# Optimization experiments

Measured on AMD Instinct MI355X. Metric: run time of the kernel, lower is better.

Reference implementation:

```python
"""Hybrid decoder block (Hymba-style parallel head groups) with two token mixers.

Per layer:
  x -> RMSNorm -> ONE combined input projection whose columns are partitioned into
     [ LRU branch (1024) | LRU gate branch (1024) | q (16x64) | k (2x64) | v (2x64) ]
     * RG-LRU group (Griffin recurrent block): causal depthwise conv (width 4) on the
       LRU branch, block-diagonal recurrence / input gates (16 blocks of 64),
       h_t = a_t*h_{t-1} + sqrt(1-a_t^2)*(i_t*x_t), a_t = sigmoid(L)^(8 r_t),
       multiplied by gelu(gate branch).
     * sliding-window GQA group (window 128, NoPE) with learned per-head sinks,
       evaluated in banded 128-query blocks against the current + previous key block.
     each group's output -> its own RMSNorm (learned gain) -> concat (2048) -> ONE output projection
  residual add
  x -> RMSNorm -> squared-ReLU MLP (4*D_MODEL) -> residual add
final RMSNorm.

Inputs: x (BATCH, SEQ, D_MODEL) float32 plus per-layer parameters stacked on a
leading DEPTH axis. Output: (BATCH, SEQ, D_MODEL).
"""
import math
import jax, jax.numpy as jnp
from jax import lax

D_MODEL = 1024
BATCH = 8
SEQ = 2048
DEPTH = 1

LRU_WIDTH = D_MODEL
LRU_BLOCKS = 16
LRU_BLOCK_W = LRU_WIDTH // LRU_BLOCKS
CONV_WIDTH = 4
LRU_C = 8.0
HEAD_DIM = 64
N_Q_HEADS = 16
N_KV_HEADS = 2
GQA_GROUP = N_Q_HEADS // N_KV_HEADS
ATTN_WIDTH = N_Q_HEADS * HEAD_DIM
KV_WIDTH = N_KV_HEADS * HEAD_DIM
WINDOW = 128
BLOCK = 128
IN_WIDTH = 2 * LRU_WIDTH + ATTN_WIDTH + 2 * KV_WIDTH
MIX_WIDTH = LRU_WIDTH + ATTN_WIDTH
D_FF = 4 * D_MODEL
EPS = 1e-6
NEG_INF = -1e30


def rmsnorm(x, g):
    x32 = x.astype(jnp.float32)
    y = x32 * lax.rsqrt(jnp.mean(x32 * x32, axis=-1, keepdims=True) + EPS)
    return (y * g.astype(jnp.float32)).astype(x.dtype)


def causal_depthwise_conv(x, w, b):
    t = x.shape[1]
    xp = jnp.pad(x, ((0, 0), (CONV_WIDTH - 1, 0), (0, 0)))
    y = sum(w[k] * xp[:, k:k + t] for k in range(CONV_WIDTH))
    return y + b


def rg_lru(x, w_a, b_a, w_x, b_x, lam):
    bsz, t, _ = x.shape
    xb = x.reshape(bsz, t, LRU_BLOCKS, LRU_BLOCK_W)
    gate_r = jax.nn.sigmoid(jnp.einsum('btnc,ncd->btnd', xb, w_a).reshape(bsz, t, LRU_WIDTH) + b_a)
    gate_i = jax.nn.sigmoid(jnp.einsum('btnc,ncd->btnd', xb, w_x).reshape(bsz, t, LRU_WIDTH) + b_x)
    r32 = gate_r.astype(jnp.float32)
    log_a = -LRU_C * r32 * jax.nn.softplus(-lam.astype(jnp.float32))
    a = jnp.exp(log_a)
    mult = jnp.sqrt(-jnp.expm1(2.0 * log_a))
    bterm = mult * (gate_i * x).astype(jnp.float32)

    def combine(lhs, rhs):
        a_l, b_l = lhs
        a_r, b_r = rhs
        return a_l * a_r, a_r * b_l + b_r

    _, h = lax.associative_scan(combine, (a, bterm), axis=1)
    return h.astype(x.dtype)


def sliding_window_sink_attention(q, k, v, sinks):
    bsz, t, _ = q.shape
    nb = t // BLOCK
    qb = q.reshape(bsz, nb, BLOCK, N_KV_HEADS, GQA_GROUP, HEAD_DIM)
    kb = k.reshape(bsz, nb, BLOCK, N_KV_HEADS, HEAD_DIM)
    vb = v.reshape(bsz, nb, BLOCK, N_KV_HEADS, HEAD_DIM)
    zero_blk = jnp.zeros_like(kb[:, :1])
    kp = jnp.concatenate([zero_blk, kb], axis=1)
    vp = jnp.concatenate([zero_blk, vb], axis=1)
    kwin = jnp.concatenate([kp[:, :-1], kp[:, 1:]], axis=2)
    vwin = jnp.concatenate([vp[:, :-1], vp[:, 1:]], axis=2)

    scale = 1.0 / math.sqrt(HEAD_DIM)
    scores = jnp.einsum('bnqhgd,bnkhd->bnhgqk', qb, kwin).astype(jnp.float32) * scale
    blk = jnp.arange(nb)[:, None, None]
    qpos = blk * BLOCK + jnp.arange(BLOCK)[None, :, None]
    kpos = (blk - 1) * BLOCK + jnp.arange(2 * BLOCK)[None, None, :]
    mask = (kpos <= qpos) & (kpos > qpos - WINDOW) & (kpos >= 0)
    scores = jnp.where(mask[None, :, None, None], scores, NEG_INF)

    sink = sinks.astype(jnp.float32).reshape(1, 1, N_KV_HEADS, GQA_GROUP, 1, 1)
    m = jnp.maximum(jnp.max(scores, axis=-1, keepdims=True), sink)
    p = jnp.exp(scores - m)
    denom = jnp.sum(p, axis=-1, keepdims=True) + jnp.exp(sink - m)
    probs = (p / denom).astype(v.dtype)
    out = jnp.einsum('bnhgqk,bnkhd->bnqhgd', probs, vwin)
    return out.reshape(bsz, t, ATTN_WIDTH)


def setup_inputs(seed: int = 0) -> dict:
    key = jax.random.key(seed)
    ks = jax.random.split(key, 24)
    f32 = jnp.float32

    def nrm(k, shape, scale):
        return jax.random.normal(k, shape, f32) * scale

    def gain(k, n):
        return jnp.ones((DEPTH, n), f32) + 0.02 * jax.random.normal(k, (DEPTH, n), f32)

    x = jax.random.normal(ks[0], (BATCH, SEQ, D_MODEL), f32)
    base = jax.random.uniform(ks[9], (DEPTH, LRU_WIDTH), f32, minval=0.9, maxval=0.999)
    s = base ** (1.0 / LRU_C)
    lru_lambda = jnp.log(s) - jnp.log1p(-s)
    return {
        "x": x,
        "norm_mix_g": gain(ks[1], D_MODEL),
        "w_in": nrm(ks[2], (DEPTH, D_MODEL, IN_WIDTH), D_MODEL ** -0.5),
        "conv_w": nrm(ks[3], (DEPTH, CONV_WIDTH, LRU_WIDTH), CONV_WIDTH ** -0.5),
        "conv_b": nrm(ks[4], (DEPTH, LRU_WIDTH), 0.02),
        "w_gate_a": nrm(ks[5], (DEPTH, LRU_BLOCKS, LRU_BLOCK_W, LRU_BLOCK_W), LRU_BLOCK_W ** -0.5),
        "b_gate_a": nrm(ks[6], (DEPTH, LRU_WIDTH), 0.02),
        "w_gate_x": nrm(ks[7], (DEPTH, LRU_BLOCKS, LRU_BLOCK_W, LRU_BLOCK_W), LRU_BLOCK_W ** -0.5),
        "b_gate_x": nrm(ks[8], (DEPTH, LRU_WIDTH), 0.02),
        "lru_lambda": lru_lambda,
        "attn_sinks": nrm(ks[10], (DEPTH, N_Q_HEADS), 0.5),
        "lru_out_g": gain(ks[11], LRU_WIDTH),
        "attn_out_g": gain(ks[12], ATTN_WIDTH),
        "w_out": nrm(ks[13], (DEPTH, MIX_WIDTH, D_MODEL), MIX_WIDTH ** -0.5),
        "norm_mlp_g": gain(ks[14], D_MODEL),
        "w_mlp_up": nrm(ks[15], (DEPTH, D_MODEL, D_FF), D_MODEL ** -0.5),
        "w_mlp_down": nrm(ks[16], (DEPTH, D_FF, D_MODEL), D_FF ** -0.5),
        "norm_final_g": jnp.ones((D_MODEL,), f32) + 0.02 * jax.random.normal(ks[17], (D_MODEL,), f32),
    }


def reference(x, norm_mix_g, w_in, conv_w, conv_b, w_gate_a, b_gate_a, w_gate_x, b_gate_x,
              lru_lambda, attn_sinks, lru_out_g, attn_out_g, w_out, norm_mlp_g,
              w_mlp_up, w_mlp_down, norm_final_g):
    s1 = LRU_WIDTH
    s2 = 2 * LRU_WIDTH
    s3 = s2 + ATTN_WIDTH
    s4 = s3 + KV_WIDTH
    for l in range(DEPTH):
        hn = rmsnorm(x, norm_mix_g[l])
        proj = jnp.einsum('btd,de->bte', hn, w_in[l])
        x_lru = proj[..., :s1]
        g_lru = proj[..., s1:s2]
        q = proj[..., s2:s3]
        k = proj[..., s3:s4]
        v = proj[..., s4:]

        xc = causal_depthwise_conv(x_lru, conv_w[l], conv_b[l])
        h = rg_lru(xc, w_gate_a[l], b_gate_a[l], w_gate_x[l], b_gate_x[l], lru_lambda[l])
        y_lru = h * jax.nn.gelu(g_lru, approximate=True)

        y_attn = sliding_window_sink_attention(q, k, v, attn_sinks[l])

        mixed = jnp.concatenate([rmsnorm(y_lru, lru_out_g[l]),
                                 rmsnorm(y_attn, attn_out_g[l])], axis=-1)
        x = x + jnp.einsum('bte,ed->btd', mixed, w_out[l])

        hm = rmsnorm(x, norm_mlp_g[l])
        up = jnp.einsum('btd,df->btf', hm, w_mlp_up[l])
        x = x + jnp.einsum('btf,fd->btd', jnp.square(jax.nn.relu(up)), w_mlp_down[l])
    return rmsnorm(x, norm_final_g)
```

## Files before the change

kernel.hip:

```cpp
#include <hip/hip_runtime.h>
#include <hip/hip_cooperative_groups.h>
#include <cstdio>
#include <cstdint>
namespace cg = cooperative_groups;
namespace pg8 {
#define PG8_LAS __attribute__((address_space(3)))
typedef unsigned short bf16_t;
typedef short bf16x8 __attribute__((ext_vector_type(8)));
typedef float f32x4 __attribute__((ext_vector_type(4)));
typedef unsigned u32x4 __attribute__((ext_vector_type(4)));
constexpr int BM = 256, BK = 64, HALF = 128, HTB = HALF * BK * 2  , STAGE_BYTES = 8 * HTB, NXCD = 8, WGM = 8;

__host__ __device__ __forceinline__ int lds_byte(int r, int c) { const int st = (r >> 4) * 2 + (c >> 5), rr = r & 15, cc = c & 31, ob = rr * 64 + cc * 2; return st * 1024 + (ob ^ (((ob >> 9) & 1) << 5)); }
__host__ __device__ __forceinline__ void stage_rc(int b, int& R, int& C) { const int st = b / 1024, sb = b % 1024, swz = sb ^ (((sb >> 9) & 1) << 5); R = (st >> 1) * 16 + swz / 64; C = (st & 1) * 32 + (swz % 64) / 2; }
__host__ __device__ __forceinline__ int perm32(int rho) { const int n = rho >> 4, i = rho & 15; return 8 * (i >> 2) + 4 * n + (i & 3); }

struct Unit { int pm, pn; };
struct Gemm { const bf16_t* A; const bf16_t* Bt; int M, N, K; };

struct StaticOrder {
    int nM, nN, nwg, G, c;
    __host__ __device__ void init(int M, int N, int G_, int c_) { nM = M / BM; nN = N / BM; nwg = nM * nN; G = G_; c = c_; }
    __host__ __device__ bool next(int i, Unit& u) const {
        const long L = (long)i * G + c; if (L >= nwg) return false;
        int wgid = (int)L; { const int q = nwg / NXCD, r = nwg % NXCD, xcd = wgid % NXCD, off = wgid / NXCD; wgid = (xcd < r ? xcd * (q + 1) : r * (q + 1) + (xcd - r) * q) + off; }
        const int nig = WGM * nN, gid = wgid / nig, fm = gid * WGM, gsz = (nM - fm) < WGM ? (nM - fm) : WGM;
        u.pm = fm + ((wgid % nig) % gsz); u.pn = (wgid % nig) / gsz; return true;
    }
    __device__ __forceinline__ void a_ready(const Unit&) const {}
    __device__ __forceinline__ void done(const Unit&) const {}
};

__device__ __forceinline__ unsigned cvt_pk_bf16(float lo, float hi) { unsigned r; asm volatile("v_cvt_pk_bf16_f32 %0, %1, %2" : "=v"(r) : "v"(lo), "v"(hi)); return r; }
typedef float f32x2 __attribute__((ext_vector_type(2)));
constexpr float RMS_EPS = 1e-6f;
__device__ __forceinline__ u32x4 pack8(f32x4 v0, f32x4 v1) { u32x4 w; w.x = cvt_pk_bf16(v0[0], v0[1]); w.y = cvt_pk_bf16(v0[2], v0[3]); w.z = cvt_pk_bf16(v1[0], v1[1]); w.w = cvt_pk_bf16(v1[2], v1[3]); return w; }

struct EpiProj {
    static constexpr bool PERM = true, AFTER_DRAIN = false, MIDK = false;
    bf16_t* O; int ldc; float qscale;
    __device__ __forceinline__ void midk(f32x4 (&)[2][2][4][2], int, int) const {}
    __device__ __forceinline__ void operator()(const f32x4 (&acc)[2][2][4][2], const Unit& u, int wr, int wc, int fr, int fq) const {
        const int row0 = u.pm * BM + wr * 64 + fr, col0 = u.pn * BM + wc * 32 + 8 * fq;
        const float sc = (u.pn >= 8 && u.pn < 12) ? qscale : 1.f;
#pragma unroll
        for (int ai = 0; ai < 2; ++ai)
#pragma unroll
            for (int m = 0; m < 4; ++m) { bf16_t* rowp = O + (size_t)(row0 + ai * HALF + m * 16) * ldc + col0;
#pragma unroll
                for (int bj = 0; bj < 2; ++bj) *(u32x4*)(rowp + bj * HALF) = pack8(acc[ai][bj][m][0] * sc, acc[ai][bj][m][1] * sc); }
    }
};
struct EpiUp {
    static constexpr bool PERM = true, AFTER_DRAIN = false, MIDK = false;
    bf16_t* O; int ldc; const float* ssq;
    __device__ __forceinline__ void midk(f32x4 (&)[2][2][4][2], int, int) const {}
    __device__ __forceinline__ void operator()(const f32x4 (&acc)[2][2][4][2], const Unit& u, int wr, int wc, int fr, int fq) const {
        const int row0 = u.pm * BM + wr * 64 + fr, col0 = u.pn * BM + wc * 32 + 8 * fq;
#pragma unroll
        for (int ai = 0; ai < 2; ++ai)
#pragma unroll
            for (int m = 0; m < 4; ++m) { const int row = row0 + ai * HALF + m * 16; const f32x4 p = *(const f32x4*)(ssq + (size_t)row * 4);
                const float rs = __builtin_amdgcn_rsqf(((p[0] + p[1]) + (p[2] + p[3])) * (1.0f / 1024.0f) + RMS_EPS);
                bf16_t* rowp = O + (size_t)row * ldc + col0;
#pragma unroll
                for (int bj = 0; bj < 2; ++bj) { f32x4 v0 = acc[ai][bj][m][0] * rs, v1 = acc[ai][bj][m][1] * rs;
#pragma unroll
                    for (int e = 0; e < 4; ++e) { const float a = fmaxf(v0[e], 0.f), b = fmaxf(v1[e], 0.f); v0[e] = a * a; v1[e] = b * b; }
                    *(u32x4*)(rowp + bj * HALF) = pack8(v0, v1); } }
    }
};
template <bool HAS_MIDK, bool HAS_B16> struct EpiRes {
    static constexpr bool PERM = true, AFTER_DRAIN = true, MIDK = HAS_MIDK;
    const float* base; float* out; bf16_t* ob; float* ssq; const PG8_LAS float* ratio; const PG8_LAS float* rsl;
    __device__ __forceinline__ void midk(f32x4 (&acc)[2][2][4][2], int wr, int fr) const {
#pragma unroll
        for (int ai = 0; ai < 2; ++ai)
#pragma unroll
            for (int m = 0; m < 4; ++m) { const float f = ratio[ai * HALF + wr * 64 + m * 16 + fr];
#pragma unroll
                for (int bj = 0; bj < 2; ++bj) { acc[ai][bj][m][0] = acc[ai][bj][m][0] * f; acc[ai][bj][m][1] = acc[ai][bj][m][1] * f; } }
    }
    __device__ __forceinline__ void fused(f32x4 (&acc)[2][2][4][2], const Unit& u, int wr, int wc, int fr, int fq, PG8_LAS unsigned char* lds, int wid, int lane) const {
        PG8_LAS float* P = (PG8_LAS float*)lds;
#pragma unroll
        for (int ai = 0; ai < 2; ++ai)
#pragma unroll
            for (int m = 0; m < 4; ++m) { const int r = ai * HALF + wr * 64 + m * 16 + fr; const size_t row = (size_t)u.pm * BM + r;
                const float rs = HAS_MIDK ? rsl[r] : 1.f; float s = 0.f;
#pragma unroll
                for (int bj = 0; bj < 2; ++bj) { const size_t off = row * 1024 + u.pn * BM + bj * HALF + wc * 32 + 8 * fq;
                    const f32x4 xa = *(const f32x4*)(base + off), xb = *(const f32x4*)(base + off + 4);
                    const f32x4 v0 = xa + acc[ai][bj][m][0] * rs, v1 = xb + acc[ai][bj][m][1] * rs;
                    *(f32x4*)(out + off) = v0; *(f32x4*)(out + off + 4) = v1;
                    if (HAS_B16) *(u32x4*)(ob + off) = pack8(v0, v1);
                    s += (v0[0] * v0[0] + v0[1] * v0[1]) + (v0[2] * v0[2] + v0[3] * v0[3]) + (v1[0] * v1[0] + v1[1] * v1[1]) + (v1[2] * v1[2] + v1[3] * v1[3]); }
                s += __shfl_xor(s, 16); s += __shfl_xor(s, 32);
                if (fq == 0) P[r * 4 + wc] = s; }
        __syncthreads();
        const int t = wid * 64 + lane;
        if (t < 256) { const float s = (P[t * 4] + P[t * 4 + 1]) + (P[t * 4 + 2] + P[t * 4 + 3]); ssq[((size_t)u.pm * BM + t) * 4 + u.pn] = s; }
    }
};

template <class Epi, class Sched, bool ALIGN_EPI = false, bool SP2 = false>
__device__ __forceinline__ void gemm_phase(PG8_LAS unsigned char* lds, const Gemm g, const Sched& S, const Epi& E) {
    const int tid = threadIdx.x, wid = __builtin_amdgcn_readfirstlane(tid >> 6), lane = tid & 63, wr = wid >> 2, wc = wid & 3, fr = lane & 15, fq = lane >> 4;
    const int K = g.K, nt = K / BK;
    unsigned voffA[2], voffB[2];
#pragma unroll
    for (int i = 0; i < 2; ++i) { int R, C; stage_rc(tid * 16 + i * 8192, R, C); const int Rb = Epi::PERM ? ((R & ~31) + perm32(R & 31)) : R;
        voffA[i] = (unsigned)(R * K + C) * 2u; voffB[i] = (unsigned)(Rb * K + C) * 2u; }
    const size_t kstep = (size_t)(BK * 2);
    const size_t hstep = (size_t)HALF * K * 2;
    const size_t tstep = 2 * hstep;
    const unsigned ldsw = (unsigned)wid * 1024u;
    const int aoff = lds_byte(wr * 64 + fr, fq * 8), boff = lds_byte(wc * 32 + fr, fq * 8);
#define PG8_SA(b, h) (((b) * 2 + (h)) * HTB)
#define PG8_SB(b, h) ((4 + (b) * 2 + (h)) * HTB)
#define PG8_STAGE(bufoff, gbase, voff) do { _Pragma("unroll") for (int _i = 0; _i < 2; ++_i) \
        __builtin_amdgcn_global_load_lds((const unsigned*)((const char*)(gbase) + (voff)[_i]), (PG8_LAS unsigned*)(lds + (bufoff) + ldsw + _i * 8192), 16, 0, 0); } while (0)
#define PG8_LDA(dst, b, h) do { _Pragma("unroll") for (int m = 0; m < 4; ++m) _Pragma("unroll") for (int k = 0; k < 2; ++k) dst[m][k] = *(const PG8_LAS bf16x8*)(lds + PG8_SA(b, h) + aoff + m * 2048 + k * 1024); } while (0)
#define PG8_LDB(dst, b, h) do { _Pragma("unroll") for (int n = 0; n < 2; ++n) _Pragma("unroll") for (int k = 0; k < 2; ++k) dst[n][k] = *(const PG8_LAS bf16x8*)(lds + PG8_SB(b, h) + boff + n * 2048 + k * 1024); } while (0)
#define PG8_MMA(ai, bj, At, Bt) do { __builtin_amdgcn_s_setprio(1); _Pragma("unroll") for (int m = 0; m < 4; ++m) _Pragma("unroll") for (int n = 0; n < 2; ++n) _Pragma("unroll") for (int k = 0; k < 2; ++k) \
        acc[ai][bj][m][n] = __builtin_amdgcn_mfma_f32_16x16x32_bf16(Bt[n][k], At[m][k], acc[ai][bj][m][n], 0, 0, 0); __builtin_amdgcn_s_setprio(0); } while (0)
#define PG8_WAIT_V(n) asm volatile("s_waitcnt vmcnt(" #n ")" ::: "memory")
#define PG8_WAIT_L(n) asm volatile("s_waitcnt lgkmcnt(" #n ")" ::: "memory")
#define PG8_BAR __builtin_amdgcn_s_barrier()
#define PG8_SCHED __builtin_amdgcn_sched_barrier(0)
    Unit cur, nxt; int ui = 0;
    if (!S.next(0, cur)) return;
    f32x4 acc[2][2][4][2];
#pragma unroll
    for (int a = 0; a < 2; ++a)
#pragma unroll
        for (int b = 0; b < 2; ++b)
#pragma unroll
            for (int m = 0; m < 4; ++m)
#pragma unroll
                for (int n = 0; n < 2; ++n) acc[a][b][m][n] = (f32x4){0.f, 0.f, 0.f, 0.f};
    bf16x8 At[4][2], B0[2][2], B1[2][2];
    const char* cA = (const char*)g.A + (size_t)cur.pm * tstep; const char* cB = (const char*)g.Bt + (size_t)cur.pn * tstep;
    S.a_ready(cur);
    if constexpr (SP2) {
        PG8_STAGE(PG8_SB(0, 0), cB, voffB); PG8_STAGE(PG8_SB(0, 1), cB + hstep, voffB); PG8_STAGE(PG8_SA(0, 0), cA, voffA); PG8_STAGE(PG8_SA(0, 1), cA + hstep, voffA);
        if (wr == 1) PG8_BAR;
        PG8_WAIT_V(2); PG8_BAR;
        PG8_STAGE(PG8_SB(1, 0), cB + kstep, voffB); PG8_STAGE(PG8_SA(1, 0), cA + kstep, voffA); PG8_STAGE(PG8_SB(1, 1), cB + hstep + kstep, voffB);
        PG8_WAIT_V(6); PG8_BAR;
    } else {
        PG8_STAGE(PG8_SB(0, 0), cB, voffB); PG8_STAGE(PG8_SA(0, 0), cA, voffA); PG8_STAGE(PG8_SB(0, 1), cB + hstep, voffB); PG8_STAGE(PG8_SA(0, 1), cA + hstep, voffA);
        if (wr == 1) PG8_BAR;
        PG8_WAIT_V(4); PG8_BAR;
        PG8_STAGE(PG8_SB(1, 0), cB + kstep, voffB); PG8_STAGE(PG8_SA(1, 0), cA + kstep, voffA); PG8_STAGE(PG8_SB(1, 1), cB + hstep + kstep, voffB);
        PG8_WAIT_V(6); PG8_BAR;
    }
    for (;;) {
        const bool has_next = S.next(ui + 1, nxt);
        const char* nA = has_next ? (const char*)g.A + (size_t)nxt.pm * tstep : cA; const char* nB = has_next ? (const char*)g.Bt + (size_t)nxt.pn * tstep : cB;
        for (int t = 0; t < nt; t += 2) {
            const bool last = (t == nt - 2);
            const char* a1 = cA + (size_t)(t + 1) * kstep;
            const char* a2 = last ? nA : cA + (size_t)(t + 2) * kstep; const char* b2 = last ? nB : cB + (size_t)(t + 2) * kstep;
            const char* a3 = a2 + kstep; const char* b3 = b2 + kstep;
            if (last && has_next) S.a_ready(nxt);
            if constexpr (Epi::MIDK) { if (t == nt / 2) E.midk(acc, wr, fr); }
            if constexpr (SP2) {
            PG8_LDB(B0, 0, 0); PG8_LDB(B1, 0, 1); PG8_SCHED; PG8_LDA(At, 0, 0); PG8_STAGE(PG8_SA(1, 1), a1 + hstep, voffA);
            PG8_WAIT_V(8); PG8_WAIT_L(0); PG8_BAR; PG8_MMA(0, 0, At, B0); PG8_MMA(0, 1, At, B1); PG8_BAR; PG8_SCHED;
            PG8_LDA(At, 0, 1); PG8_STAGE(PG8_SB(0, 0), b2, voffB); PG8_STAGE(PG8_SB(0, 1), b2 + hstep, voffB); PG8_STAGE(PG8_SA(0, 0), a2, voffA);
            PG8_WAIT_V(8); PG8_WAIT_L(0); PG8_BAR; PG8_MMA(1, 0, At, B0); PG8_MMA(1, 1, At, B1); PG8_BAR; PG8_SCHED;
            PG8_LDB(B0, 1, 0); PG8_LDB(B1, 1, 1); PG8_SCHED; PG8_LDA(At, 1, 0); PG8_STAGE(PG8_SA(0, 1), a2 + hstep, voffA);
            PG8_WAIT_V(8); PG8_WAIT_L(0); PG8_BAR; PG8_MMA(0, 0, At, B0); PG8_MMA(0, 1, At, B1); PG8_BAR; PG8_SCHED;
            PG8_LDA(At, 1, 1); PG8_STAGE(PG8_SB(1, 0), b3, voffB); PG8_STAGE(PG8_SB(1, 1), b3 + hstep, voffB); PG8_STAGE(PG8_SA(1, 0), a3, voffA);
            PG8_WAIT_V(8); PG8_WAIT_L(0); PG8_BAR; PG8_MMA(1, 0, At, B0); PG8_MMA(1, 1, At, B1); PG8_BAR; PG8_SCHED;
            } else {
            PG8_LDB(B0, 0, 0); PG8_SCHED; PG8_LDA(At, 0, 0); PG8_STAGE(PG8_SA(1, 1), a1 + hstep, voffA);
            PG8_WAIT_L(8); PG8_BAR; PG8_WAIT_L(0); PG8_MMA(0, 0, At, B0); PG8_BAR; PG8_SCHED;
            PG8_LDB(B1, 0, 1); PG8_STAGE(PG8_SB(0, 0), b2, voffB);
            PG8_BAR; PG8_WAIT_L(0); PG8_MMA(0, 1, At, B1); PG8_BAR;
            PG8_LDA(At, 0, 1); PG8_STAGE(PG8_SA(0, 0), a2, voffA);
            PG8_BAR; PG8_WAIT_L(0); PG8_MMA(1, 0, At, B0); PG8_BAR; PG8_SCHED;
            PG8_STAGE(PG8_SB(0, 1), b2 + hstep, voffB);
            PG8_WAIT_V(6); PG8_BAR; PG8_MMA(1, 1, At, B1); PG8_BAR;
            PG8_LDB(B0, 1, 0); PG8_SCHED; PG8_LDA(At, 1, 0); PG8_STAGE(PG8_SA(0, 1), a2 + hstep, voffA);
            PG8_WAIT_L(8); PG8_BAR; PG8_WAIT_L(0); PG8_MMA(0, 0, At, B0); PG8_BAR; PG8_SCHED;
            PG8_LDB(B1, 1, 1); PG8_STAGE(PG8_SB(1, 0), b3, voffB);
            PG8_BAR; PG8_WAIT_L(0); PG8_MMA(0, 1, At, B1); PG8_BAR;
            PG8_LDA(At, 1, 1); PG8_STAGE(PG8_SA(1, 0), a3, voffA);
            PG8_BAR; PG8_WAIT_L(0); PG8_MMA(1, 0, At, B0); PG8_BAR; PG8_SCHED;
            PG8_STAGE(PG8_SB(1, 1), b3 + hstep, voffB);
            PG8_WAIT_V(6); PG8_BAR; PG8_MMA(1, 1, At, B1); PG8_BAR;
            }
        }
        if constexpr (ALIGN_EPI) { if (wr == 0) PG8_BAR; }
        if constexpr (!Epi::AFTER_DRAIN) { E(acc, cur, wr, wc, fr, fq); S.done(cur); }
        if (!has_next) break;
#pragma unroll
        for (int a = 0; a < 2; ++a)
#pragma unroll
            for (int b = 0; b < 2; ++b)
#pragma unroll
                for (int m = 0; m < 4; ++m)
#pragma unroll
                    for (int n = 0; n < 2; ++n) acc[a][b][m][n] = (f32x4){0.f, 0.f, 0.f, 0.f};
        cur = nxt; cA = nA; cB = nB; ++ui;
        if constexpr (ALIGN_EPI) { if (wr == 1) PG8_BAR; }
    }
    PG8_WAIT_V(0);
    if constexpr (!ALIGN_EPI) { if (wr == 0) PG8_BAR; }
    PG8_BAR;
    if constexpr (Epi::AFTER_DRAIN) { E.fused(acc, cur, wr, wc, fr, fq, lds, wid, lane); S.done(cur); }
#undef PG8_SA
#undef PG8_SB
#undef PG8_STAGE
#undef PG8_LDA
#undef PG8_LDB
#undef PG8_MMA
#undef PG8_WAIT_V
#undef PG8_WAIT_L
#undef PG8_BAR
#undef PG8_SCHED
}
}
constexpr int NB = 8, SEQ = 2048, DM = 1024, M = NB * SEQ, INW = 3328, MIXW = 2048, FF = 4096;
constexpr int OFF_G = 1024, OFF_Q = 2048, OFF_K = 3072, OFF_V = 3200;
constexpr float LOG2E = 1.4426950408889634f;
constexpr float QSCALE = 0.125f * LOG2E;
constexpr int NWAVES = 8;
constexpr size_t MiB = 1u << 20;
constexpr size_t WS_WIN = 1 * MiB, WS_WOUT = 8 * MiB, WS_WUP = 12 * MiB, WS_WDN = 20 * MiB, WS_WG = 28 * MiB;
constexpr size_t WS_SSQ_LRU = 29 * MiB  , WS_SSQ_ATT = 31 * MiB  ;
constexpr size_t WS_HN = 32 * MiB  , WS_PROJ = 64 * MiB  , WS_MIX = 168 * MiB  ;
constexpr size_t WS_H = 64 * MiB  ;
constexpr size_t WS_SSQ_X1 = 232 * MiB  , WS_SSQ_X2 = 233 * MiB, WS_END = 234 * MiB;
constexpr int RING_BYTES = 131072, TAB_OFF = RING_BYTES + 512, LDS_BYTES = 147456;

#define LAS __attribute__((address_space(3)))
typedef unsigned short bf16;
typedef unsigned v4u __attribute__((ext_vector_type(4)));
typedef unsigned v2u __attribute__((ext_vector_type(2)));
typedef float f32x4 __attribute__((ext_vector_type(4)));
typedef float f32x16 __attribute__((ext_vector_type(16)));
typedef short bf16x8 __attribute__((ext_vector_type(8)));
typedef short s16x4 __attribute__((ext_vector_type(4)));
__device__ __forceinline__ float bf2f(unsigned short h) { return __uint_as_float((unsigned)h << 16); }
__device__ __forceinline__ unsigned pk2(float lo, float hi) { return pg8::cvt_pk_bf16(lo, hi); }
__device__ __forceinline__ float wave_sum(float v) {
#pragma unroll
    for (int o = 1; o < 64; o <<= 1) v += __shfl_xor(v, o);
    return v;
}
__device__ __forceinline__ void p0_transpose_item(const float* W, int K, int N, bf16* WT, const float* gain, LAS float* scr, int item, int lane) {
    const int nblk = N / 32, kb = item / nblk, nb = item % nblk, k0 = 64 * kb, n0 = 32 * nb;
#pragma unroll 8
    for (int i = 0; i < 32; ++i) { const int kk = 2 * i + (lane >> 5); float v = W[(size_t)(k0 + kk) * N + n0 + (lane & 31)]; if (gain) v *= gain[k0 + kk]; scr[kk * 33 + (lane & 31)] = v; }
    asm volatile("s_waitcnt lgkmcnt(0)" ::: "memory");
    const int c = lane & 7;
#pragma unroll
    for (int j = 0; j < 4; ++j) { const int n = (lane >> 3) + 8 * j; const LAS float* s = scr + (8 * c) * 33 + n;
        v4u o; o.x = pk2(s[0 * 33], s[1 * 33]); o.y = pk2(s[2 * 33], s[3 * 33]); o.z = pk2(s[4 * 33], s[5 * 33]); o.w = pk2(s[6 * 33], s[7 * 33]);
        *(v4u*)(WT + (size_t)(n0 + n) * K + k0 + 8 * c) = o; }
    asm volatile("s_waitcnt lgkmcnt(0)" ::: "memory");
}
struct Args { const float* in[18]; float* out; unsigned char* ws; };

__device__ __forceinline__ void p0_prologue(const Args& A, LAS unsigned char* lds, int vcu, int G, int wave, int lane) {
    LAS float* scr = (LAS float*)(lds + wave * 16384);
    const int gw = vcu * NWAVES + wave, NGW = G * NWAVES;
    unsigned char* ws = A.ws;
    constexpr int I_IN = (DM / 64) * (INW / 32), I_OUT = (MIXW / 64) * (DM / 32), I_UP = (DM / 64) * (FF / 32), I_DN = (FF / 64) * (DM / 32), I_G = 2 * 16 * 2;
    constexpr int NITEMS = I_IN + I_OUT + I_UP + I_DN + I_G;
    for (int it = gw; it < NITEMS; it += NGW) {
        int r = it;
        if (r < I_IN) { p0_transpose_item(A.in[2], DM, INW, (bf16*)(ws + WS_WIN), nullptr, scr, r, lane); continue; } r -= I_IN;
        if (r < I_OUT) { const int kb = r / (DM / 32); const float* g = (kb < 16) ? A.in[11] : (A.in[12] - 1024);
            p0_transpose_item(A.in[13], MIXW, DM, (bf16*)(ws + WS_WOUT), g, scr, r, lane); continue; } r -= I_OUT;
        if (r < I_UP) { p0_transpose_item(A.in[15], DM, FF, (bf16*)(ws + WS_WUP), A.in[14], scr, r, lane); continue; } r -= I_UP;
        if (r < I_DN) { p0_transpose_item(A.in[16], FF, DM, (bf16*)(ws + WS_WDN), nullptr, scr, r, lane); continue; } r -= I_DN;
        { const int gate = r / 32, n = (r % 32) / 2, sub = r % 2;
          p0_transpose_item(A.in[gate ? 7 : 5] + n * 4096, 64, 64, (bf16*)(ws + WS_WG) + gate * 65536 + n * 4096, nullptr, scr, sub, lane); }
    }
    const f32x4* gp = (const f32x4*)A.in[1] + lane;
    for (int m = gw; m < M; m += NGW) {
        const f32x4* xr = (const f32x4*)(A.in[0] + (size_t)m * DM) + lane;
        f32x4 v[4]; float s = 0.f;
#pragma unroll
        for (int j = 0; j < 4; ++j) { v[j] = xr[64 * j]; s += (v[j].x * v[j].x + v[j].y * v[j].y) + (v[j].z * v[j].z + v[j].w * v[j].w); }
        const float rs = 1.0f / sqrtf(wave_sum(s) * (1.f / DM) + 1e-6f);
        unsigned long long* o8 = (unsigned long long*)((bf16*)(ws + WS_HN) + (size_t)m * DM) + lane;
#pragma unroll
        for (int j = 0; j < 4; ++j) { const f32x4 g = gp[64 * j]; o8[64 * j] = (unsigned long long)pk2(v[j].x * rs * g.x, v[j].y * rs * g.y) | ((unsigned long long)pk2(v[j].z * rs * g.z, v[j].w * rs * g.w) << 32); }
    }
}

__device__ __forceinline__ int crow(int r, int hi) { return (r & 3) + 8 * (r >> 2) + 4 * hi; }
__device__ __forceinline__ void attn_unit(LAS unsigned char* lds, int b, int j, int kvh, const bf16* proj, const float* sinks, bf16* mixed, float* ssq_attn) {
    const int tid = threadIdx.x, lane = tid & 63, wave = tid >> 6, r32 = lane & 31, hi = lane >> 5;
    constexpr int VROW = 264;
    LAS unsigned char* Kl = lds;
    LAS unsigned short* Vt = (LAS unsigned short*)(lds + 32768);
    const size_t rowb = (size_t)b * SEQ; const int tok0 = (j - 1) * 128;
    __syncthreads();
#pragma unroll
    for (int it = 0; it < 4; ++it) { const int idx = tid + it * 512, key = idx >> 3, c = idx & 7, tok = tok0 + key;
        v4u kv = (v4u){0u, 0u, 0u, 0u}, vv = (v4u){0u, 0u, 0u, 0u};
        if (tok >= 0) { const bf16* p = proj + (rowb + tok) * INW + OFF_K + kvh * 64 + c * 8; kv = *(const v4u*)p; vv = *(const v4u*)(p + 128); }
        *(LAS v4u*)(Kl + c * 4096 + key * 16) = kv;
        LAS unsigned short* vp = Vt + (c * 8) * VROW + key;
        vp[0 * VROW] = (unsigned short)(vv.x & 0xffffu); vp[1 * VROW] = (unsigned short)(vv.x >> 16);
        vp[2 * VROW] = (unsigned short)(vv.y & 0xffffu); vp[3 * VROW] = (unsigned short)(vv.y >> 16);
        vp[4 * VROW] = (unsigned short)(vv.z & 0xffffu); vp[5 * VROW] = (unsigned short)(vv.z >> 16);
        vp[6 * VROW] = (unsigned short)(vv.w & 0xffffu); vp[7 * VROW] = (unsigned short)(vv.w >> 16); }
    __syncthreads();
    const int head = kvh * 8 + wave;
    const float sink2 = sinks[head] * LOG2E;
#pragma unroll 1
    for (int s = 0; s < 4; ++s) {
        const size_t qrow = rowb + j * 128 + 32 * s + r32;
        bf16x8 qf[4];
#pragma unroll
        for (int ks = 0; ks < 4; ++ks) qf[ks] = *(const bf16x8*)(proj + qrow * INW + OFF_Q + head * 64 + 16 * ks + 8 * hi);
        f32x16 S[5];
#pragma unroll
        for (int t5 = 0; t5 < 5; ++t5) { const int kt = s + t5; f32x16 a = {};
#pragma unroll
            for (int ks = 0; ks < 4; ++ks) { const bf16x8 kf = *(const LAS bf16x8*)(Kl + (2 * ks + hi) * 4096 + (32 * kt + r32) * 16); a = __builtin_amdgcn_mfma_f32_32x32x16_bf16(kf, qf[ks], a, 0, 0, 0); }
            S[t5] = a; }
        const int qi = 32 * s + r32; const int jkmin = (j == 0) ? 128 : 0;
        float mx = -1e30f;
#pragma unroll
        for (int t5 = 0; t5 < 5; ++t5)
#pragma unroll
            for (int r = 0; r < 16; ++r) { const int jk = 32 * (s + t5) + crow(r, hi); const int dq = jk - qi; const bool ok = (dq >= 1) && (dq <= 128) && (jk >= jkmin);
                const float v = ok ? S[t5][r] : -1e30f; S[t5][r] = v; mx = fmaxf(mx, v); }
        mx = fmaxf(mx, __shfl_xor(mx, 32)); mx = fmaxf(mx, sink2);
        float l = 0.f;
#pragma unroll
        for (int t5 = 0; t5 < 5; ++t5)
#pragma unroll
            for (int r = 0; r < 16; ++r) { const float p = __builtin_amdgcn_exp2f(S[t5][r] - mx); S[t5][r] = p; l += p; }
        l += __shfl_xor(l, 32); l += __builtin_amdgcn_exp2f(sink2 - mx);
        f32x16 O[2]; O[0] = (f32x16){}; O[1] = (f32x16){};
#pragma unroll
        for (int t5 = 0; t5 < 5; ++t5)
#pragma unroll
            for (int k2 = 0; k2 < 2; ++k2) { const int kb = 32 * (s + t5) + 16 * k2 + 4 * hi;
                v4u pw; pw.x = pk2(S[t5][8 * k2 + 0], S[t5][8 * k2 + 1]); pw.y = pk2(S[t5][8 * k2 + 2], S[t5][8 * k2 + 3]); pw.z = pk2(S[t5][8 * k2 + 4], S[t5][8 * k2 + 5]); pw.w = pk2(S[t5][8 * k2 + 6], S[t5][8 * k2 + 7]);
                const bf16x8 pb = __builtin_bit_cast(bf16x8, pw);
#pragma unroll
                for (int dt = 0; dt < 2; ++dt) { const LAS unsigned short* vr = Vt + (32 * dt + r32) * VROW + kb;
                    const v2u lo = *(const LAS v2u*)vr, hh = *(const LAS v2u*)(vr + 8);
                    const v4u vw = (v4u){lo.x, lo.y, hh.x, hh.y};
                    O[dt] = __builtin_amdgcn_mfma_f32_32x32x16_bf16(__builtin_bit_cast(bf16x8, vw), pb, O[dt], 0, 0, 0); } }
        const float inv = 1.0f / l; float sq = 0.f;
        bf16* orow = mixed + qrow * MIXW + 1024 + head * 64;
#pragma unroll
        for (int dt = 0; dt < 2; ++dt)
#pragma unroll
            for (int g4 = 0; g4 < 4; ++g4) { const float o0 = O[dt][4 * g4] * inv, o1 = O[dt][4 * g4 + 1] * inv, o2 = O[dt][4 * g4 + 2] * inv, o3 = O[dt][4 * g4 + 3] * inv;
                sq += (o0 * o0 + o1 * o1) + (o2 * o2 + o3 * o3);
                v2u w; w.x = pk2(o0, o1); w.y = pk2(o2, o3); *(v2u*)(orow + 32 * dt + 8 * g4 + 4 * hi) = w; }
        sq += __shfl_xor(sq, 32);
        if (hi == 0) ssq_attn[qrow * 16 + head] = sq;
    }
}

__device__ __forceinline__ float sigm(float z) { return __builtin_amdgcn_rcpf(1.0f + __builtin_amdgcn_exp2f(-z * LOG2E)); }
__device__ __forceinline__ void lru_load_x(bf16x8 (&xr)[2][4], const bf16* xcol, size_t rowb, int t) {
#pragma unroll
    for (int tap = 0; tap < 4; ++tap) { const int tt = t - 3 + tap;
#pragma unroll
        for (int ks = 0; ks < 2; ++ks) { bf16x8 v = (bf16x8){0, 0, 0, 0, 0, 0, 0, 0}; if (tt >= 0) v = *(const bf16x8*)(xcol + (rowb + tt) * INW + 32 * ks); xr[ks][tap] = v; } }
}
__device__ __forceinline__ void lru_unit(LAS unsigned char* lds, int b, int n, int half, const bf16* proj, const bf16* WgA, const bf16* WgX, const float* conv_w, const float* conv_b,
                                         const float* b_a, const float* b_x, const float* lam, bf16* mixed, float* ssq_lru) {
    const int tid = threadIdx.x, lane = tid & 63, wave = tid >> 6, fr = lane & 15, fq = lane >> 4;
    LAS float* cwl = (LAS float*)lds;
    LAS float* exch = (LAS float*)(lds + 2048);
    LAS float* xcs = (LAS float*)(lds + 8192) + wave * (16 * 36);
    __syncthreads();
    if (tid < 320) { const int tap = tid >> 6, c = tid & 63; cwl[tid] = tap < 4 ? conv_w[tap * 1024 + n * 64 + c] : conv_b[n * 64 + c]; }
    __syncthreads();
    bf16x8 wa[2][2], wx[2][2]; float ba[2], bx[2], c1[2], hc[2];
#pragma unroll
    for (int nt = 0; nt < 2; ++nt) { const int dl = 32 * half + 16 * nt + fr, ch = n * 64 + dl;
#pragma unroll
        for (int ks = 0; ks < 2; ++ks) { const size_t idx = (size_t)(n * 64 + dl) * 64 + 32 * ks + 8 * fq; wa[nt][ks] = *(const bf16x8*)(WgA + idx); wx[nt][ks] = *(const bf16x8*)(WgX + idx); }
        ba[nt] = b_a[ch]; bx[nt] = b_x[ch]; const float L = lam[ch];
        const float sp = (L < -20.f) ? -L : log1pf(expf(-L));
        c1[nt] = -8.0f * sp * LOG2E; hc[nt] = 0.f; }
    const size_t rowb = (size_t)b * SEQ;
    const bf16* xcol = proj + n * 64 + 8 * fq;
    bf16x8 xcur[2][4];
    lru_load_x(xcur, xcol, rowb, wave * 16 + fr);
#pragma unroll 1
    for (int chunk = 0; chunk < 16; ++chunk) {
        const int tb = chunk * 128 + wave * 16;
        bf16x8 xnext[2][4];
        { const int cn = chunk < 15 ? chunk + 1 : 15; lru_load_x(xnext, xcol, rowb, cn * 128 + wave * 16 + fr); }
        unsigned short gv[2][4];
#pragma unroll
        for (int nt = 0; nt < 2; ++nt)
#pragma unroll
            for (int i = 0; i < 4; ++i) gv[nt][i] = proj[(rowb + tb + 4 * fq + i) * INW + OFF_G + n * 64 + 32 * half + 16 * nt + fr];
        float xc[2][8];
#pragma unroll
        for (int ks = 0; ks < 2; ++ks) {
            const f32x4 b0 = *(const LAS f32x4*)(cwl + 256 + 32 * ks + 8 * fq), b1 = *(const LAS f32x4*)(cwl + 256 + 32 * ks + 8 * fq + 4);
#pragma unroll
            for (int e = 0; e < 4; ++e) { xc[ks][e] = b0[e]; xc[ks][4 + e] = b1[e]; }
#pragma unroll
            for (int tap = 0; tap < 4; ++tap) { const f32x4 w0 = *(const LAS f32x4*)(cwl + tap * 64 + 32 * ks + 8 * fq), w1 = *(const LAS f32x4*)(cwl + tap * 64 + 32 * ks + 8 * fq + 4);
#pragma unroll
                for (int e = 0; e < 4; ++e) { xc[ks][e] += w0[e] * bf2f((unsigned short)xcur[ks][tap][e]); xc[ks][4 + e] += w1[e] * bf2f((unsigned short)xcur[ks][tap][4 + e]); } } }
        bf16x8 af[2];
#pragma unroll
        for (int ks = 0; ks < 2; ++ks) { v4u w; w.x = pk2(xc[ks][0], xc[ks][1]); w.y = pk2(xc[ks][2], xc[ks][3]); w.z = pk2(xc[ks][4], xc[ks][5]); w.w = pk2(xc[ks][6], xc[ks][7]); af[ks] = __builtin_bit_cast(bf16x8, w); }
        f32x4 ra[2], ia[2];
#pragma unroll
        for (int nt = 0; nt < 2; ++nt) { ra[nt] = (f32x4){0.f, 0.f, 0.f, 0.f}; ia[nt] = (f32x4){0.f, 0.f, 0.f, 0.f};
#pragma unroll
            for (int ks = 0; ks < 2; ++ks) { ra[nt] = __builtin_amdgcn_mfma_f32_16x16x32_bf16(af[ks], wa[nt][ks], ra[nt], 0, 0, 0); ia[nt] = __builtin_amdgcn_mfma_f32_16x16x32_bf16(af[ks], wx[nt][ks], ia[nt], 0, 0, 0); } }
        { const int ks = half; LAS float* wp = xcs + fr * 36 + 8 * fq;
          *(LAS f32x4*)wp = (f32x4){xc[ks][0], xc[ks][1], xc[ks][2], xc[ks][3]}; *(LAS f32x4*)(wp + 4) = (f32x4){xc[ks][4], xc[ks][5], xc[ks][6], xc[ks][7]}; }
        __builtin_amdgcn_wave_barrier(); asm volatile("s_waitcnt lgkmcnt(0)" ::: "memory");
        float Al[2][4], Hl[2][4], Ai[2], Hi[2];
#pragma unroll
        for (int nt = 0; nt < 2; ++nt) { float a_run = 1.f, h_run = 0.f;
#pragma unroll
            for (int i = 0; i < 4; ++i) { const float xv = xcs[(4 * fq + i) * 36 + 16 * nt + fr];
                const float r = sigm(ra[nt][i] + ba[nt]), ig = sigm(ia[nt][i] + bx[nt]);
                const float la2 = c1[nt] * r, a = __builtin_amdgcn_exp2f(la2);
                const float x2 = la2 * (2.0f * 0.6931471805599453f);
                const float em = (x2 > -0.03f) ? -x2 * (1.0f + x2 * (0.5f + x2 * (0.16666667f + x2 * 0.041666668f))) : 1.0f - a * a;
                const float bt = __builtin_amdgcn_sqrtf(em) * (ig * xv);
                h_run = a * h_run + bt; a_run *= a; Al[nt][i] = a_run; Hl[nt][i] = h_run; }
            float A = a_run, H = h_run;
            { const float Ap = __shfl_up(A, 16), Hp = __shfl_up(H, 16); if (fq >= 1) { H = A * Hp + H; A = A * Ap; } }
            { const float Ap = __shfl_up(A, 32), Hp = __shfl_up(H, 32); if (fq >= 2) { H = A * Hp + H; A = A * Ap; } }
            Ai[nt] = A; Hi[nt] = H; }
        __builtin_amdgcn_wave_barrier();
        const int buf = chunk & 1;
        if (fq == 3) {
#pragma unroll
            for (int nt = 0; nt < 2; ++nt) { LAS float* e = exch + ((buf * 8 + wave) * 32 + nt * 16 + fr) * 2; e[0] = Ai[nt]; e[1] = Hi[nt]; } }
        __syncthreads();
        float sq[4] = {0.f, 0.f, 0.f, 0.f}; float yv[2][4];
#pragma unroll
        for (int nt = 0; nt < 2; ++nt) {
            float hw = hc[nt], hin_w = 0.f;
#pragma unroll
            for (int w = 0; w < 8; ++w) { const LAS float* e = exch + ((buf * 8 + w) * 32 + nt * 16 + fr) * 2; const float Aw = e[0], Hw = e[1]; if (w == wave) hin_w = hw; hw = Aw * hw + Hw; }
            hc[nt] = hw;
            float Aex = __shfl_up(Ai[nt], 16), Hex = __shfl_up(Hi[nt], 16); if (fq == 0) { Aex = 1.f; Hex = 0.f; }
            const float hin = Aex * hin_w + Hex;
#pragma unroll
            for (int i = 0; i < 4; ++i) { const float h = Hl[nt][i] + Al[nt][i] * hin; const float g = bf2f(gv[nt][i]);
                const float u2 = 1.5957691216057308f * (g + 0.044715f * g * g * g);
                const float y = h * g * sigm(u2); yv[nt][i] = y; sq[i] += y * y; } }
#pragma unroll
        for (int i = 0; i < 4; ++i) { float s = sq[i]; s += __shfl_xor(s, 1); s += __shfl_xor(s, 2); s += __shfl_xor(s, 4); s += __shfl_xor(s, 8);
            const size_t row = rowb + tb + 4 * fq + i;
            if (fr == 0) ssq_lru[row * 32 + n * 2 + half] = s;
#pragma unroll
            for (int nt = 0; nt < 2; ++nt) { bf16 hb = (bf16)(pk2(yv[nt][i], 0.f) & 0xffffu); mixed[row * MIXW + n * 64 + 32 * half + 16 * nt + fr] = hb; } }
#pragma unroll
        for (int ks = 0; ks < 2; ++ks)
#pragma unroll
            for (int tap = 0; tap < 4; ++tap) xcur[ks][tap] = xnext[ks][tap];
    }
}

__global__ void __launch_bounds__(NWAVES * 64, 2) fwd_megakernel(Args args) {
    extern __shared__ __attribute__((aligned(16))) unsigned char lds_raw[];
    LAS unsigned char* lds = (LAS unsigned char*)lds_raw;
    cg::grid_group grid = cg::this_grid();
    const int tid = threadIdx.x, lane = tid & 63, wave = __builtin_amdgcn_readfirstlane(tid >> 6);
    const int G = gridDim.x, bx = blockIdx.x, vcu = (G % 8 == 0) ? (bx % 8) * (G / 8) + bx / 8 : bx;
    unsigned char* ws = args.ws;
    bf16* HN = (bf16*)(ws + WS_HN); bf16* PROJ = (bf16*)(ws + WS_PROJ); bf16* MIX = (bf16*)(ws + WS_MIX); bf16* HB = (bf16*)(ws + WS_H);
    float* SSQ_LRU = (float*)(ws + WS_SSQ_LRU); float* SSQ_ATT = (float*)(ws + WS_SSQ_ATT); float* SSQ_X1 = (float*)(ws + WS_SSQ_X1); float* SSQ_X2 = (float*)(ws + WS_SSQ_X2);

    p0_prologue(args, lds, vcu, G, wave, lane);
    grid.sync();

    { pg8::Gemm g{HN, (const bf16*)(ws + WS_WIN), M, INW, DM}; pg8::StaticOrder S; S.init(M, INW, G, bx);
      pg8::EpiProj E{PROJ, INW, QSCALE};
      pg8::gemm_phase<pg8::EpiProj, pg8::StaticOrder, true, true>(lds, g, S, E); }
    grid.sync();

    for (int u = vcu; u < 256; u += G) attn_unit(lds, u >> 5, (u >> 1) & 15, u & 1, PROJ, args.in[10], MIX, SSQ_ATT);
    for (int u = vcu; u < 256; u += G) lru_unit(lds, u >> 5, (u >> 1) & 15, u & 1, PROJ, (const bf16*)(ws + WS_WG), (const bf16*)(ws + WS_WG) + 65536, args.in[3], args.in[4], args.in[6], args.in[8], args.in[9], MIX, SSQ_LRU);
    grid.sync();

    { pg8::Gemm g{MIX, (const bf16*)(ws + WS_WOUT), M, DM, MIXW}; pg8::StaticOrder S; S.init(M, DM, G, bx);
      LAS float* ratio = (LAS float*)(lds + TAB_OFF); LAS float* rsl = ratio + 256;
      pg8::Unit u0; const bool has = S.next(0, u0);
      __syncthreads();
      if (has && tid < 256) { const size_t row = (size_t)u0.pm * 256 + tid; float sl = 0.f, sa = 0.f;
          const f32x4* pl = (const f32x4*)(SSQ_LRU + row * 32); const f32x4* pa = (const f32x4*)(SSQ_ATT + row * 16);
#pragma unroll
          for (int i = 0; i < 8; ++i) { const f32x4 v = pl[i]; sl += (v[0] + v[1]) + (v[2] + v[3]); }
#pragma unroll
          for (int i = 0; i < 4; ++i) { const f32x4 v = pa[i]; sa += (v[0] + v[1]) + (v[2] + v[3]); }
          const float rl = 1.0f / sqrtf(sl * (1.f / 1024.f) + 1e-6f), ra = 1.0f / sqrtf(sa * (1.f / 1024.f) + 1e-6f);
          ratio[tid] = rl / ra; rsl[tid] = ra; }
      __syncthreads();
      typedef pg8::EpiRes<true, true> EO;
      EO E{args.in[0], args.out, HN, SSQ_X1, ratio, rsl};
      pg8::gemm_phase<EO, pg8::StaticOrder, false, true>(lds, g, S, E); }
    grid.sync();

    { pg8::Gemm g{HN, (const bf16*)(ws + WS_WUP), M, FF, DM}; pg8::StaticOrder S; S.init(M, FF, G, bx);
      pg8::EpiUp E{HB, FF, SSQ_X1};
      pg8::gemm_phase<pg8::EpiUp, pg8::StaticOrder, true, true>(lds, g, S, E); }
    grid.sync();

    { pg8::Gemm g{HB, (const bf16*)(ws + WS_WDN), M, DM, FF}; pg8::StaticOrder S; S.init(M, DM, G, bx);
      typedef pg8::EpiRes<false, false> ED;
      ED E{args.out, args.out, nullptr, SSQ_X2, nullptr, nullptr};
      pg8::gemm_phase<ED, pg8::StaticOrder, false, true>(lds, g, S, E); }
    grid.sync();

    { const int gw = vcu * NWAVES + wave, NGW = G * NWAVES; const f32x4* gp = (const f32x4*)args.in[17] + lane;
      for (int m = gw; m < M; m += NGW) { const f32x4 p = *(const f32x4*)(SSQ_X2 + (size_t)m * 4);
          const float rs = 1.0f / sqrtf(((p[0] + p[1]) + (p[2] + p[3])) * (1.f / DM) + 1e-6f);
          f32x4* xr = (f32x4*)(args.out + (size_t)m * DM) + lane;
#pragma unroll
          for (int j = 0; j < 4; ++j) { const f32x4 v = xr[64 * j], g4 = gp[64 * j]; xr[64 * j] = v * rs * g4; } } }
}

extern "C" void kernel_launch(void* const* d_in, const int* in_sizes, int n_in, void* d_out, int out_size, void* d_ws, size_t ws_size, hipStream_t stream) {
    static int grid = 0;
    if (grid == 0) {
        int dev = 0, cus = 0, per_cu = 0;
        (void)hipGetDevice(&dev); (void)hipDeviceGetAttribute(&cus, hipDeviceAttributeMultiprocessorCount, dev);
        if (hipFuncSetAttribute((const void*)fwd_megakernel, hipFuncAttributeMaxDynamicSharedMemorySize, LDS_BYTES) != hipSuccess) fprintf(stderr, "kernel_launch: hipFuncSetAttribute failed\n");
        if (hipOccupancyMaxActiveBlocksPerMultiprocessor(&per_cu, (const void*)fwd_megakernel, NWAVES * 64, LDS_BYTES) != hipSuccess || per_cu < 1) per_cu = 1;
        (void)hipGetLastError();
        grid = cus * per_cu; if (grid > 256) grid = 256; if (grid < 1) grid = 256;
        if (n_in != 18 || ws_size < WS_END) fprintf(stderr, "kernel_launch: unexpected n_in %d / ws %zu\n", n_in, ws_size);
    }
    Args a{};
    for (int i = 0; i < 18; ++i) a.in[i] = (const float*)d_in[i];
    a.out = (float*)d_out; a.ws = (unsigned char*)d_ws;
    void* kargs[] = {&a};
    hipError_t e = hipLaunchCooperativeKernel((const void*)fwd_megakernel, dim3(grid), dim3(NWAVES * 64), kargs, LDS_BYTES, stream);
    if (e != hipSuccess) fprintf(stderr, "cooperative launch failed: %s (grid %d)\n", hipGetErrorString(e), grid);
}
```

Baseline: 824.6 us.

## Replace cooperative grid.sync with hierarchical per-XCD atomic barrier

```diff
diff --git a/kernel.hip b/kernel.hip
--- a/kernel.hip
+++ b/kernel.hip
@@ -472,6 +472,74 @@
     }
 }
 
+#define XB_TMO      128
+#define XB_XCNT(j)  (256  + 64 * (j))
+#define XB_XSUB(j)  (1280 + 64 * (j))
+#define XB_XGEN(j)  (2304 + 64 * (j))
+#define XB_TOP      3328
+#define XB_TOPGEN   3392
+#define XCD_BAR_WORDS 3456
+#define XB_SPIN_CAP (1u << 18)
+
+__device__ __forceinline__ unsigned xb_ld(unsigned* p)              { return __hip_atomic_load(p, __ATOMIC_RELAXED, __HIP_MEMORY_SCOPE_AGENT); }
+__device__ __forceinline__ unsigned xb_add(unsigned* p, unsigned v) { return __hip_atomic_fetch_add(p, v, __ATOMIC_RELAXED, __HIP_MEMORY_SCOPE_AGENT); }
+__device__ __forceinline__ unsigned xb_xcc_id() { return (unsigned)__builtin_amdgcn_s_getreg((3 << 11) | 20) & 0xFu; }
+#define XB_SPIN(cond, bar) do { unsigned _sp = 0; while (cond) { __builtin_amdgcn_s_sleep(1); \
+    if ((++_sp & 255u) == 0u) { if (xb_ld(&(bar)[XB_TMO])) break; if (_sp > XB_SPIN_CAP) { atomicAdd(&(bar)[XB_TMO], 1u); break; } } } } while (0)
+
+struct XcdBarrier {
+    unsigned* bar; unsigned x;
+    volatile LAS unsigned* st;
+};
+
+__device__ __forceinline__ XcdBarrier xcd_barrier_post(unsigned* bar, volatile LAS unsigned* st) {
+    XcdBarrier b; b.bar = bar; b.x = xb_xcc_id(); b.st = st;
+    if (threadIdx.x == 0) (void)xb_add(&bar[XB_XCNT(b.x)], 1u);
+    return b;
+}
+__device__ __forceinline__ void xcd_barrier_complete(unsigned* bar, unsigned x, unsigned& nloc, unsigned& nx) {
+    const unsigned G = gridDim.x * gridDim.y * gridDim.z;
+    unsigned sum, cnt, mine, sp = 0u;
+    for (;;) {
+        sum = 0u; cnt = 0u; mine = 0u;
+#pragma unroll
+        for (unsigned j = 0; j < 16; ++j) { const unsigned c = xb_ld(&bar[XB_XCNT(j)]); sum += c; cnt += (c > 0u) ? 1u : 0u; mine = (j == x) ? c : mine; }
+        if (sum == G) break;
+        __builtin_amdgcn_s_sleep(1);
+        if ((++sp & 255u) == 0u) { if (xb_ld(&bar[XB_TMO])) break; if (sp > XB_SPIN_CAP) { atomicAdd(&bar[XB_TMO], 1u); break; } }
+    }
+    nloc = mine > 0u ? mine : 1u; nx = cnt > 0u ? cnt : 1u;
+}
+
+__device__ __forceinline__ void xcd_barrier(const XcdBarrier& b) {
+    asm volatile("s_waitcnt vmcnt(0)" ::: "memory");
+    __syncthreads();
+    if (threadIdx.x == 0) {
+        unsigned* bar = b.bar;
+        __builtin_amdgcn_s_waitcnt(0);
+        unsigned nloc = b.st[0], nx = b.st[1];
+        if (nloc == 0u) { xcd_barrier_complete(bar, b.x, nloc, nx); b.st[0] = nloc; b.st[1] = nx; }
+        const unsigned old = xb_add(&bar[XB_XSUB(b.x)], 1u);
+        const unsigned gen = old / nloc;
+        if (old + 1u == (gen + 1u) * nloc) {
+            __builtin_amdgcn_fence(__ATOMIC_RELEASE, "agent");
+            asm volatile("s_waitcnt vmcnt(0)" ::: "memory");
+            const unsigned og = xb_add(&bar[XB_TOP], 1u);
+            const unsigned tg = og / nx;
+            if (og + 1u == (tg + 1u) * nx) xb_add(&bar[XB_TOPGEN], 1u);
+            else XB_SPIN(xb_ld(&bar[XB_TOPGEN]) == tg, bar);
+            __builtin_amdgcn_fence(__ATOMIC_ACQUIRE, "agent");
+            xb_add(&bar[XB_XGEN(b.x)], 1u);
+            asm volatile("s_waitcnt vmcnt(0)" ::: "memory");
+        } else {
+            XB_SPIN(xb_ld(&bar[XB_XGEN(b.x)]) == gen, bar);
+            __builtin_amdgcn_fence(__ATOMIC_ACQUIRE, "agent");
+            asm volatile("s_waitcnt vmcnt(0)" ::: "memory");
+        }
+    }
+    __syncthreads();
+}
+
 __global__ void __launch_bounds__(NWAVES * 64, 2) fwd_megakernel(Args args) {
     extern __shared__ __attribute__((aligned(16))) unsigned char lds_raw[];
     LAS unsigned char* lds = (LAS unsigned char*)lds_raw;
@@ -482,17 +550,24 @@
     bf16* HN = (bf16*)(ws + WS_HN); bf16* PROJ = (bf16*)(ws + WS_PROJ); bf16* MIX = (bf16*)(ws + WS_MIX); bf16* HB = (bf16*)(ws + WS_H);
     float* SSQ_LRU = (float*)(ws + WS_SSQ_LRU); float* SSQ_ATT = (float*)(ws + WS_SSQ_ATT); float* SSQ_X1 = (float*)(ws + WS_SSQ_X1); float* SSQ_X2 = (float*)(ws + WS_SSQ_X2);
 
+    unsigned* barw = (unsigned*)ws;
+    if (bx == 0) for (int i = tid; i < XCD_BAR_WORDS; i += NWAVES * 64) __hip_atomic_store(barw + i, 0u, __ATOMIC_RELAXED, __HIP_MEMORY_SCOPE_AGENT);
+    volatile LAS unsigned* bst = (volatile LAS unsigned*)(lds + 140000);
+    if (tid == 0) { bst[0] = 0u; bst[1] = 0u; }
+    __threadfence();
+    __syncthreads();
     p0_prologue(args, lds, vcu, G, wave, lane);
     grid.sync();
+    const XcdBarrier xbar = xcd_barrier_post(barw, bst);
 
     { pg8::Gemm g{HN, (const bf16*)(ws + WS_WIN), M, INW, DM}; pg8::StaticOrder S; S.init(M, INW, G, bx);
       pg8::EpiProj E{PROJ, INW, QSCALE};
       pg8::gemm_phase<pg8::EpiProj, pg8::StaticOrder, true, true>(lds, g, S, E); }
-    grid.sync();
+    xcd_barrier(xbar);
 
     for (int u = vcu; u < 256; u += G) attn_unit(lds, u >> 5, (u >> 1) & 15, u & 1, PROJ, args.in[10], MIX, SSQ_ATT);
     for (int u = vcu; u < 256; u += G) lru_unit(lds, u >> 5, (u >> 1) & 15, u & 1, PROJ, (const bf16*)(ws + WS_WG), (const bf16*)(ws + WS_WG) + 65536, args.in[3], args.in[4], args.in[6], args.in[8], args.in[9], MIX, SSQ_LRU);
-    grid.sync();
+    xcd_barrier(xbar);
 
     { pg8::Gemm g{MIX, (const bf16*)(ws + WS_WOUT), M, DM, MIXW}; pg8::StaticOrder S; S.init(M, DM, G, bx);
       LAS float* ratio = (LAS float*)(lds + TAB_OFF); LAS float* rsl = ratio + 256;
@@ -510,18 +585,18 @@
       typedef pg8::EpiRes<true, true> EO;
       EO E{args.in[0], args.out, HN, SSQ_X1, ratio, rsl};
       pg8::gemm_phase<EO, pg8::StaticOrder, false, true>(lds, g, S, E); }
-    grid.sync();
+    xcd_barrier(xbar);
 
     { pg8::Gemm g{HN, (const bf16*)(ws + WS_WUP), M, FF, DM}; pg8::StaticOrder S; S.init(M, FF, G, bx);
       pg8::EpiUp E{HB, FF, SSQ_X1};
       pg8::gemm_phase<pg8::EpiUp, pg8::StaticOrder, true, true>(lds, g, S, E); }
-    grid.sync();
+    xcd_barrier(xbar);
 
     { pg8::Gemm g{HB, (const bf16*)(ws + WS_WDN), M, DM, FF}; pg8::StaticOrder S; S.init(M, DM, G, bx);
       typedef pg8::EpiRes<false, false> ED;
       ED E{args.out, args.out, nullptr, SSQ_X2, nullptr, nullptr};
       pg8::gemm_phase<ED, pg8::StaticOrder, false, true>(lds, g, S, E); }
-    grid.sync();
+    xcd_barrier(xbar);
 
     { const int gw = vcu * NWAVES + wave, NGW = G * NWAVES; const f32x4* gp = (const f32x4*)args.in[17] + lane;
       for (int m = gw; m < M; m += NGW) { const f32x4 p = *(const f32x4*)(SSQ_X2 + (size_t)m * 4);
```

Measured after the change: 713.1 us. 1.16x faster.
